# Optimization experiments

Measured on AMD Instinct MI355X. Metric: run time of the kernel, lower is better.

## Reference

```python
"""Hybrid decoder trunk: 4 layers of an interleaved + parallel hybrid with Hymba-style meta tokens.

Even layers: RG-LRU (Griffin) and chunked gated linear attention (GLA) run as parallel head
groups behind one combined input projection and one output projection. Odd layers: multi-head
latent attention (DeepSeek-V3 MLA) with a decoupled rotary key. Every branch is gated
Mamba-block style by a SiLU path of its own width. Pre-RMSNorm, plain residual adds, final RMSNorm.

Inputs : x (BATCH, SEQ, D_MODEL) float32, positions (BATCH, SEQ) int32, learned parameters.
Output : (BATCH, SEQ, D_MODEL); the 16 prepended meta tokens are dropped.
"""
import jax, jax.numpy as jnp
from jax import lax
import numpy as np

D_MODEL = 1024
BATCH = 8
SEQ = 2048
DEPTH = 4

N_META = 16
EPS = 1e-6
RNN_WIDTH = D_MODEL
RNN_BLOCKS = 8
RNN_BLOCK = RNN_WIDTH // RNN_BLOCKS
CONV_WIDTH = 4
RGLRU_C = 8.0
GLA_HEADS = 4
GLA_DK = D_MODEL // 2 // GLA_HEADS
GLA_DV = D_MODEL // GLA_HEADS
GLA_GATE_RANK = 16
GLA_TAU = 16.0
GLA_CHUNK = 64
MLA_HEADS = 16
MLA_NOPE = 64
MLA_ROPE = 32
MLA_V = 64
MLA_Q_RANK = D_MODEL // 2
MLA_KV_RANK = D_MODEL // 4
ROPE_BASE = 10000.0
Q_BLOCK = 128

N_AB = (DEPTH + 1) // 2
N_C = DEPTH // 2

EVEN_SPLITS = (RNN_WIDTH, RNN_WIDTH, GLA_HEADS * GLA_DK, GLA_HEADS * GLA_DK,
               GLA_HEADS * GLA_DV, GLA_GATE_RANK, GLA_HEADS * GLA_DV)
EVEN_IN = sum(EVEN_SPLITS)
EVEN_MIX = RNN_WIDTH + GLA_HEADS * GLA_DV
ODD_SPLITS = (MLA_Q_RANK, MLA_KV_RANK, MLA_ROPE, MLA_HEADS * MLA_V)
ODD_IN = sum(ODD_SPLITS)
ODD_MIX = MLA_HEADS * MLA_V


def _split(t, sizes):
    idx = np.cumsum(sizes)[:-1].tolist()
    return jnp.split(t, idx, axis=-1)


def rmsnorm(x, g):
    xf = x.astype(jnp.float32)
    y = xf * lax.rsqrt(jnp.mean(xf * xf, axis=-1, keepdims=True) + EPS)
    return (y * g.astype(jnp.float32)).astype(x.dtype)


def apply_rope(x, cos, sin):
    xf = x.astype(jnp.float32)
    x1, x2 = jnp.split(xf, 2, axis=-1)
    return jnp.concatenate([x1 * cos - x2 * sin, x2 * cos + x1 * sin], axis=-1).astype(x.dtype)


def causal_conv(x, w, b):
    T = x.shape[1]
    xp = jnp.pad(x, ((0, 0), (CONV_WIDTH - 1, 0), (0, 0)))
    y = xp[:, 0:T] * w[0]
    for k in range(1, CONV_WIDTH):
        y = y + xp[:, k:k + T] * w[k]
    return y + b


def rglru(x, gate_a_w, gate_a_b, gate_x_w, gate_x_b, lam):
    B, T, _ = x.shape
    xf = x.astype(jnp.float32)
    xb = xf.reshape(B, T, RNN_BLOCKS, RNN_BLOCK)
    r = jax.nn.sigmoid(jnp.einsum('btgi,gij->btgj', xb, gate_a_w.astype(jnp.float32)).reshape(B, T, RNN_WIDTH)
                       + gate_a_b.astype(jnp.float32))
    i = jax.nn.sigmoid(jnp.einsum('btgi,gij->btgj', xb, gate_x_w.astype(jnp.float32)).reshape(B, T, RNN_WIDTH)
                       + gate_x_b.astype(jnp.float32))
    log_a = -RGLRU_C * r * jax.nn.softplus(-lam.astype(jnp.float32))
    a = jnp.exp(log_a)
    u = jnp.sqrt(-jnp.expm1(2.0 * log_a)) * (i * xf)

    def combine(e1, e2):
        a1, b1 = e1
        a2, b2 = e2
        return a1 * a2, a2 * b1 + b2

    _, h = lax.associative_scan(combine, (a, u), axis=1)
    return h.astype(x.dtype)


def gla_chunked(q, k, v, log_alpha):
    B, T, H, DK = q.shape
    DV = v.shape[-1]
    dtype = v.dtype
    pad = (-N_META) % GLA_CHUNK
    padf = lambda t: jnp.pad(t.astype(jnp.float32), ((0, 0), (pad, 0), (0, 0), (0, 0)))
    q, k, v, la = padf(q), padf(k), padf(v), padf(log_alpha)
    Tp = T + pad
    N = Tp // GLA_CHUNK

    def chunks(t):
        return t.reshape(B, N, GLA_CHUNK, H, t.shape[-1]).transpose(1, 0, 3, 2, 4)

    q, k, v, la = chunks(q), chunks(k), chunks(v), chunks(la)
    b = jnp.cumsum(la, axis=3)
    b_last = b[:, :, :, -1:, :]
    q_dec = q * jnp.exp(b)
    k_inv = k * jnp.exp(-b)
    k_end = k * jnp.exp(b_last - b)
    causal = jnp.tril(jnp.ones((GLA_CHUNK, GLA_CHUNK), dtype=bool))
    s = jnp.where(causal, jnp.einsum('nbhcd,nbhsd->nbhcs', q_dec, k_inv), 0.0)
    o_intra = jnp.einsum('nbhcs,nbhse->nbhce', s, v)

    def step(S, inp):
        qd, ke, vv, bl = inp
        o = jnp.einsum('bhcd,bhde->bhce', qd, S)
        S = jnp.exp(bl)[:, :, 0, :, None] * S + jnp.einsum('bhcd,bhce->bhde', ke, vv)
        return S, o

    S0 = jnp.zeros((B, H, DK, DV), jnp.float32)
    _, o_inter = lax.scan(step, S0, (q_dec, k_end, v, b_last))
    o = (o_intra + o_inter).transpose(1, 0, 3, 2, 4).reshape(B, Tp, H, DV)[:, pad:]
    return o.astype(dtype)


def ab_mixer(h, w_in, conv_w, conv_b, gate_a_w, gate_a_b, gate_x_w, gate_x_b, lam,
             alpha_w, alpha_b, gla_norm, w_out):
    B, T, _ = h.shape
    xa, ga, q, k, v, ad, gb = _split(h @ w_in, EVEN_SPLITS)
    ya = rglru(causal_conv(xa, conv_w, conv_b), gate_a_w, gate_a_b, gate_x_w, gate_x_b, lam)
    ya = ya * jax.nn.silu(ga)
    q = q.reshape(B, T, GLA_HEADS, GLA_DK) * (GLA_DK ** -0.5)
    k = k.reshape(B, T, GLA_HEADS, GLA_DK)
    v = v.reshape(B, T, GLA_HEADS, GLA_DV)
    log_alpha = jax.nn.log_sigmoid((ad @ alpha_w + alpha_b).astype(jnp.float32)) / GLA_TAU
    log_alpha = log_alpha.reshape(B, T, GLA_HEADS, GLA_DK)
    ob = rmsnorm(gla_chunked(q, k, v, log_alpha), gla_norm).reshape(B, T, GLA_HEADS * GLA_DV)
    ob = ob * jax.nn.silu(gb)
    return jnp.concatenate([ya, ob], axis=-1) @ w_out


def causal_mla_attention(q_nope, q_rope, k_nope, k_rope, v):
    T = q_nope.shape[1]
    Tp = -(-T // Q_BLOCK) * Q_BLOCK
    padt = lambda t: jnp.pad(t, ((0, 0), (0, Tp - T)) + ((0, 0),) * (t.ndim - 2))
    q_nope, q_rope, k_nope, k_rope, v = map(padt, (q_nope, q_rope, k_nope, k_rope, v))
    scale = (MLA_NOPE + MLA_ROPE) ** -0.5
    outs = []
    for n in range(Tp // Q_BLOCK):
        q0, q1 = n * Q_BLOCK, (n + 1) * Q_BLOCK
        s = (jnp.einsum('bqhd,bkhd->bhqk', q_nope[:, q0:q1], k_nope[:, :q1])
             + jnp.einsum('bqhr,bkr->bhqk', q_rope[:, q0:q1], k_rope[:, :q1]))
        s = s.astype(jnp.float32) * scale
        qi = jnp.arange(q0, q1)[:, None]
        ki = jnp.arange(q1)[None, :]
        s = jnp.where(ki <= qi, s, -jnp.inf)
        p = jax.nn.softmax(s, axis=-1).astype(v.dtype)
        outs.append(jnp.einsum('bhqk,bkhd->bqhd', p, v[:, :q1]))
    return jnp.concatenate(outs, axis=1)[:, :T]


def mla_mixer(h, w_in, q_norm, w_q_up, kv_norm, w_kv_up, w_out, cos, sin):
    B, T, _ = h.shape
    cq, ckv, k_rope, gate = _split(h @ w_in, ODD_SPLITS)
    q = (rmsnorm(cq, q_norm) @ w_q_up).reshape(B, T, MLA_HEADS, MLA_NOPE + MLA_ROPE)
    q_nope, q_rope = q[..., :MLA_NOPE], q[..., MLA_NOPE:]
    kv = (rmsnorm(ckv, kv_norm) @ w_kv_up).reshape(B, T, MLA_HEADS, MLA_NOPE + MLA_V)
    k_nope, v = kv[..., :MLA_NOPE], kv[..., MLA_NOPE:]
    q_rope = apply_rope(q_rope, cos[:, :, None, :], sin[:, :, None, :])
    k_rope = apply_rope(k_rope, cos, sin)
    o = causal_mla_attention(q_nope, q_rope, k_nope, k_rope, v).reshape(B, T, ODD_MIX)
    return (o * jax.nn.silu(gate)) @ w_out


def setup_inputs(seed: int = 0) -> dict:
    key = jax.random.key(seed)
    ks = iter(jax.random.split(key, 32))
    nrm = lambda shape, scale: jax.random.normal(next(ks), shape, jnp.float32) * scale
    u = jax.random.uniform(next(ks), (N_AB, RNN_WIDTH), jnp.float32, 0.9, 0.999)
    s = u ** (1.0 / RGLRU_C)
    lam = jnp.log(s) - jnp.log1p(-s)
    return {
        "x": nrm((BATCH, SEQ, D_MODEL), 1.0),
        "positions": jnp.broadcast_to(jnp.arange(SEQ, dtype=jnp.int32)[None], (BATCH, SEQ)),
        "meta_tokens": nrm((N_META, D_MODEL), 1.0),
        "ab_norm": 1.0 + nrm((N_AB, D_MODEL), 0.1),
        "ab_w_in": nrm((N_AB, D_MODEL, EVEN_IN), D_MODEL ** -0.5),
        "ab_conv_w": nrm((N_AB, CONV_WIDTH, RNN_WIDTH), CONV_WIDTH ** -0.5),
        "ab_conv_b": nrm((N_AB, RNN_WIDTH), 0.01),
        "ab_gate_a_w": nrm((N_AB, RNN_BLOCKS, RNN_BLOCK, RNN_BLOCK), RNN_BLOCK ** -0.5),
        "ab_gate_a_b": nrm((N_AB, RNN_WIDTH), 0.01),
        "ab_gate_x_w": nrm((N_AB, RNN_BLOCKS, RNN_BLOCK, RNN_BLOCK), RNN_BLOCK ** -0.5),
        "ab_gate_x_b": nrm((N_AB, RNN_WIDTH), 0.01),
        "ab_lru_lambda": lam,
        "ab_alpha_w": nrm((N_AB, GLA_GATE_RANK, GLA_HEADS * GLA_DK), GLA_GATE_RANK ** -0.5),
        "ab_alpha_b": nrm((N_AB, GLA_HEADS * GLA_DK), 0.1),
        "ab_gla_norm": 1.0 + nrm((N_AB, GLA_DV), 0.1),
        "ab_w_out": nrm((N_AB, EVEN_MIX, D_MODEL), EVEN_MIX ** -0.5),
        "c_norm": 1.0 + nrm((N_C, D_MODEL), 0.1),
        "c_w_in": nrm((N_C, D_MODEL, ODD_IN), D_MODEL ** -0.5),
        "c_q_norm": 1.0 + nrm((N_C, MLA_Q_RANK), 0.1),
        "c_w_q_up": nrm((N_C, MLA_Q_RANK, MLA_HEADS * (MLA_NOPE + MLA_ROPE)), MLA_Q_RANK ** -0.5),
        "c_kv_norm": 1.0 + nrm((N_C, MLA_KV_RANK), 0.1),
        "c_w_kv_up": nrm((N_C, MLA_KV_RANK, MLA_HEADS * (MLA_NOPE + MLA_V)), MLA_KV_RANK ** -0.5),
        "c_w_out": nrm((N_C, ODD_MIX, D_MODEL), ODD_MIX ** -0.5),
        "final_norm": 1.0 + nrm((D_MODEL,), 0.1),
    }


def reference(x, positions, meta_tokens, ab_norm, ab_w_in, ab_conv_w, ab_conv_b, ab_gate_a_w,
              ab_gate_a_b, ab_gate_x_w, ab_gate_x_b, ab_lru_lambda, ab_alpha_w, ab_alpha_b,
              ab_gla_norm, ab_w_out, c_norm, c_w_in, c_q_norm, c_w_q_up, c_kv_norm, c_w_kv_up,
              c_w_out, final_norm):
    B = x.shape[0]
    meta = jnp.broadcast_to(meta_tokens.astype(x.dtype)[None], (B, N_META, D_MODEL))
    h = jnp.concatenate([meta, x], axis=1)
    meta_pos = jnp.broadcast_to(jnp.arange(N_META, dtype=positions.dtype)[None], (B, N_META))
    pos = jnp.concatenate([meta_pos, positions + N_META], axis=1)
    inv_freq = ROPE_BASE ** (-jnp.arange(0, MLA_ROPE, 2, dtype=jnp.float32) / MLA_ROPE)
    ang = pos.astype(jnp.float32)[..., None] * inv_freq
    cos, sin = jnp.cos(ang), jnp.sin(ang)
    for layer in range(DEPTH):
        j = layer // 2
        if layer % 2 == 0:
            h = h + ab_mixer(rmsnorm(h, ab_norm[j]), ab_w_in[j], ab_conv_w[j], ab_conv_b[j],
                             ab_gate_a_w[j], ab_gate_a_b[j], ab_gate_x_w[j], ab_gate_x_b[j],
                             ab_lru_lambda[j], ab_alpha_w[j], ab_alpha_b[j], ab_gla_norm[j],
                             ab_w_out[j])
        else:
            h = h + mla_mixer(rmsnorm(h, c_norm[j]), c_w_in[j], c_q_norm[j], c_w_q_up[j],
                              c_kv_norm[j], c_w_kv_up[j], c_w_out[j], cos, sin)
    h = rmsnorm(h, final_norm)
    return h[:, N_META:]
```

## Files before the change

kernel.hip:

```cpp
#include <hip/hip_runtime.h>
#include <hip/hip_cooperative_groups.h>
#include <cstdio>
#include <cmath>
namespace cg = cooperative_groups;

typedef unsigned short bf16_t;
typedef short bf16x8 __attribute__((ext_vector_type(8)));
typedef float f32x4 __attribute__((ext_vector_type(4)));
typedef unsigned u32x4 __attribute__((ext_vector_type(4)));
typedef unsigned u32x2 __attribute__((ext_vector_type(2)));

constexpr int T_ = 2064;
constexpr int M_ = 8 * T_;
constexpr int TP_ = 2112;
constexpr float EPS_ = 1e-6f;
constexpr int SMEM_BYTES = 75776;
constexpr float QSCALE_MLA = 0.10206207261596575f * 1.4426950408889634f;

constexpr size_t W_PER_J = 11796480;
constexpr size_t W_IN_E = 0, W_OUT_E = 5373952, W_IN_O = 7471104, W_Q = 9437184, W_KV = 10223616, W_O = 10747904;

struct Params {
  const float* x; const int* positions; const float* meta;
  const float *ab_norm, *ab_w_in, *ab_conv_w, *ab_conv_b, *ab_gate_a_w, *ab_gate_a_b, *ab_gate_x_w, *ab_gate_x_b,
// ... 54 lines not shown
  return __builtin_bit_cast(unsigned, r);
}
__device__ __forceinline__ f32x4 scale4(f32x4 a, float r) {
  asm volatile("" : "+v"(r));
  float x0 = a[0] * r, x1 = a[1] * r, x2 = a[2] * r, x3 = a[3] * r;
  asm volatile("" : "+v"(x0), "+v"(x1), "+v"(x2), "+v"(x3));
  return (f32x4){x0, x1, x2, x3};
}
__device__ __forceinline__ float bf2f(bf16_t v) { return __uint_as_float(((unsigned)v) << 16); }
__device__ __forceinline__ float bflo(unsigned v) { return __uint_as_float(v << 16); }
__device__ __forceinline__ float bfhi(unsigned v) { return __uint_as_float(v & 0xffff0000u); }
__device__ __forceinline__ bf16_t f2bf(float f) { return (bf16_t)(cvt_pk_bf16(f, 0.f) & 0xffffu); }
__device__ __forceinline__ float sigmoidf_(float x) { return __builtin_amdgcn_rcpf(1.f + __expf(-x)); }
__device__ __forceinline__ float siluf_(float x) { return x * __builtin_amdgcn_rcpf(1.f + __expf(-x)); }
__device__ __forceinline__ bf16x8 as_bf16x8(u32x4 v) { return __builtin_bit_cast(bf16x8, v); }
__device__ __forceinline__ int opaque_tid() { int t = threadIdx.x; asm volatile("" : "+v"(t)); return t; }
__device__ __forceinline__ int xcd_bid(int bid) { const int gpx = gridDim.x >> 3; return (bid & 7) * gpx + (bid >> 3); }
__device__ __forceinline__ int opaque_bid() { int t = blockIdx.x; asm volatile("" : "+s"(t)); return t; }
#define MFMA16(a, b, c) __builtin_amdgcn_mfma_f32_16x16x32_bf16((a), (b), (c), 0, 0, 0)

__shared__ __attribute__((aligned(16))) unsigned char smem[SMEM_BYTES + 16];

#define XB_TMO      128
#define XB_XCNT(j)  (256  + 64 * (j))
#define XB_XSUB(j)  (1280 + 64 * (j))
#define XB_XGEN(j)  (2304 + 64 * (j))
#define XB_TOP      3328
#define XB_TOPGEN   3392
#define XCD_BAR_WORDS 3456
#define XB_SPIN_CAP (1u << 18)
#define LAS __attribute__((address_space(3)))
constexpr size_t BAR_OFF = 260046848;

__device__ __forceinline__ unsigned xb_ld(unsigned* p)              { return __hip_atomic_load(p, __ATOMIC_RELAXED, __HIP_MEMORY_SCOPE_AGENT); }
__device__ __forceinline__ unsigned xb_add(unsigned* p, unsigned v) { return __hip_atomic_fetch_add(p, v, __ATOMIC_RELAXED, __HIP_MEMORY_SCOPE_AGENT); }
__device__ __forceinline__ unsigned xb_xcc_id() { return (unsigned)__builtin_amdgcn_s_getreg((3 << 11) | 20) & 0xFu; }
// ... 84 lines not shown
#pragma unroll
  for (int i = 0; i < 4; ++i) {
    const int c = tid + 256 * i;
    const int nl2 = c >> 4, kc = c & 15;
    float t[8];
#pragma unroll
    for (int jj = 0; jj < 8; ++jj) t[jj] = tl[(kc * 8 + jj) * 65 + nl2];
    u32x4 pk;
    pk.x = cvt_pk_bf16(t[0], t[1]); pk.y = cvt_pk_bf16(t[2], t[3]); pk.z = cvt_pk_bf16(t[4], t[5]); pk.w = cvt_pk_bf16(t[6], t[7]);
    *(u32x4*)(dst + (size_t)(n0 + nl2) * K + k0 + kc * 8) = pk;
  }
  __syncthreads();
}

__device__ __forceinline__ void phase_prologue(const Params& p, const WS& ws) {
  for (int id = opaque_bid(); id < 2880; id += gridDim.x) {
    const int j = id / 1440; int r = id - j * 1440;
    bf16_t* wb = ws.W + (size_t)j * W_PER_J;
    if (r < 656) convert_tile(p.ab_w_in + (size_t)j * 1024 * 5136, 1024, 5136, wb + W_IN_E, 0, p.ab_norm + j * 1024, r);
    else if ((r -= 656) < 256) convert_tile(p.ab_w_out + (size_t)j * 2048 * 1024, 2048, 1024, wb + W_OUT_E, 3, nullptr, r);
    else if ((r -= 256) < 240) convert_tile(p.c_w_in + (size_t)j * 1024 * 1824, 1024, 1824, wb + W_IN_O, 1, p.c_norm + j * 1024, r);
    else if ((r -= 240) < 96) convert_tile(p.c_w_q_up + (size_t)j * 512 * 1536, 512, 1536, wb + W_Q, 2, p.c_q_norm + j * 512, r);
    else if ((r -= 96) < 64) convert_tile(p.c_w_kv_up + (size_t)j * 256 * 2048, 256, 2048, wb + W_KV, 3, p.c_kv_norm + j * 256, r);
    else { r -= 64; convert_tile(p.c_w_out + (size_t)j * 1024 * 1024, 1024, 1024, wb + W_O, 3, nullptr, r); }
  }
  const size_t gtid = (size_t)opaque_bid() * 256 + opaque_tid(), gsz = (size_t)gridDim.x * 256;
  for (size_t idx0 = gtid; idx0 < (size_t)M_ * 256; idx0 += 4 * gsz) {
    float4 v4[4];
#pragma unroll
    for (int q = 0; q < 4; ++q) {
      const size_t idx = idx0 + q * gsz;
      v4[q] = make_float4(0.f, 0.f, 0.f, 0.f);
      if (idx < (size_t)M_ * 256) {
        const int row = (int)(idx >> 8), c4 = (int)(idx & 255);
        const int b = row / T_, t = row - b * T_;
        const float* src = t < 16 ? p.meta + (size_t)t * 1024 : p.x + ((size_t)b * 2048 + (t - 16)) * 1024;
        v4[q] = *(const float4*)(src + c4 * 4);
      }
    }
#pragma unroll
    for (int q = 0; q < 4; ++q) {
// ... 135 lines not shown
        u32x2 nh; nh.x = cvt_pk_bf16(h0, h1); nh.y = cvt_pk_bf16(h2, h3);
        u32x2 nl; nl.x = cvt_pk_bf16(h0 - bflo(nh.x), h1 - bfhi(nh.x)); nl.y = cvt_pk_bf16(h2 - bflo(nh.y), h3 - bfhi(nh.y));
        if (!dry) { *(u32x2*)(ws.HHI + off) = nh; *(u32x2*)(ws.HLO + off) = nl; }
      }
  }
}

__device__ __forceinline__ float sumsq8(bf16x8 v) {
  const u32x4 u = __builtin_bit_cast(u32x4, v);
  float s = 0.f, t;
  t = bflo(u.x); s += t * t; t = bfhi(u.x); s += t * t; t = bflo(u.y); s += t * t; t = bfhi(u.y); s += t * t;
  t = bflo(u.z); s += t * t; t = bfhi(u.z); s += t * t; t = bflo(u.w); s += t * t; t = bfhi(u.w); s += t * t;
  return s;
}
__device__ __forceinline__ void tile_of(int pos, int ntn, int& mt, int& nt) {
  const int full = 128 * ntn;
  if (pos < full) { const int panel = pos / (8 * ntn); const int rem = pos - panel * 8 * ntn; nt = rem >> 3; mt = panel * 8 + (rem & 7); }
  else { mt = 128; nt = pos - full; }
}
template <bool RS, int EPI, int TI>
__device__ __forceinline__ void gemm_stream(const WS& ws, const bf16_t* A0, const bf16_t* A1, int lda, int ktsplit, int kstride,
                                            const bf16_t* __restrict__ W, int K, float invK, int ntn, int ntiles, int bid, bool dry) {
  constexpr int BM = (TI == 5) ? 129 : 128;
  constexpr int ASTG = 16384;
  unsigned char* As = smem;
  unsigned char* Bs = smem + 2 * ASTG;
  float* rsl = (float*)(smem + 65536);
  int xbase = 66048;
  asm volatile("" : "+v"(xbase));
  unsigned char* Ax0 = smem + xbase;
  const int tid = opaque_tid(), lane = tid & 63, w = tid >> 6, wm = w >> 1, wn = w & 1, lr = lane & 15, lq = lane >> 4;
  const int G = gridDim.x;
  const int nk = K >> 6;
  if (bid < ntiles) {
    const int my_tiles = (ntiles - 1 - bid) / G + 1;
    const int last_id = bid + (my_tiles - 1) * G;
    const int S = my_tiles * nk;
    f32x4 acc[4][TI];
#pragma unroll
    for (int a = 0; a < 4; ++a)
#pragma unroll
      for (int b = 0; b < TI; ++b) acc[a][b] = (f32x4){0.f, 0.f, 0.f, 0.f};
    u32x4 ra0[4], rb0[4], ra1[4], rb1[4];
    u32x4 rx0 = (u32x4){0u, 0u, 0u, 0u}, rx1 = (u32x4){0u, 0u, 0u, 0u};
    float ss[5] = {0.f, 0.f, 0.f, 0.f, 0.f};
    int l_id = bid, l_kt = 0, c_id = bid, c_kt = 0, st_kt = 0;
    const int srow = tid >> 3;
    const int soff = srow * 128 + (((tid & 7) ^ (srow & 7)) << 4);

    auto issue = [&](u32x4 (&ra)[4], u32x4 (&rb)[4], u32x4& rx) {
      const int idc = l_id < last_id ? l_id : last_id;
      int mt, nt; tile_of(idc, ntn, mt, nt);
      const bf16_t* A = (l_kt < ktsplit) ? A0 : A1;
      const int kk = (l_kt < ktsplit) ? l_kt : l_kt - ktsplit;
      const bf16_t* ap = A + (size_t)(mt * BM + srow) * lda + kk * kstride + (tid & 7) * 8;
      const bf16_t* wp = W + (size_t)(nt * 128 + srow) * K + l_kt * 64 + (tid & 7) * 8;
#pragma unroll
      for (int i = 0; i < 4; ++i) {
        ra[i] = *(const u32x4*)(ap + (size_t)i * 32 * lda);
        rb[i] = *(const u32x4*)(wp + (size_t)i * 32 * K);
      }
      if (TI == 5) { if (srow == 0) rx = *(const u32x4*)(ap + (size_t)128 * lda); }
      if (++l_kt == nk) { l_kt = 0; l_id += G; }
    };
    auto store = [&](const u32x4 (&ra)[4], const u32x4 (&rb)[4], const u32x4& rx, int buf) {
#pragma unroll
      for (int i = 0; i < 4; ++i) {
        if (RS) ss[i] += sumsq8(__builtin_bit_cast(bf16x8, ra[i]));
        *(u32x4*)(As + buf * ASTG + i * 4096 + soff) = ra[i];
        *(u32x4*)(Bs + buf * 16384 + i * 4096 + soff) = rb[i];
      }
      if (TI == 5) {
        if (RS) ss[4] += sumsq8(__builtin_bit_cast(bf16x8, rx));
        if (srow == 0) *(u32x4*)(Ax0 + buf * 128 + ((tid & 7) << 4)) = rx;
      }
      if (RS) {
        if (++st_kt == nk) {
          st_kt = 0;
#pragma unroll
          for (int i = 0; i < TI; ++i) {
            float t = ss[i];
            t += __shfl_xor(t, 1); t += __shfl_xor(t, 2); t += __shfl_xor(t, 4);
            if ((tid & 7) == 0 && i < 4) rsl[srow + 32 * i] = rsqrtf(t * invK + EPS_);
            ss[i] = 0.f;
          }
        }
// ... 16 lines not shown
        if (TI == 5) xf[TI - 1] = *(const bf16x8*)(Ax + ((ks * 4 + lq) << 4));
#pragma unroll
        for (int ni = 0; ni < 4; ++ni)
#pragma unroll
          for (int ti = 0; ti < TI; ++ti) acc[ni][ti] = MFMA16(wf[ni], xf[ti], acc[ni][ti]);
      }
    };
    auto tile_end = [&]() {
      float rs[TI];
#pragma unroll
      for (int ti = 0; ti < TI; ++ti) rs[ti] = 1.f;
      if (RS) {
#pragma unroll
        for (int ti = 0; ti < TI; ++ti) rs[ti] = rsl[(ti < 4 ? wn * 64 + ti * 16 : 0) + lr];
      }
      int mt, nt; tile_of(c_id, ntn, mt, nt);
      gemm_epilogue<EPI, TI>(ws, acc, rs, mt * BM, nt * 128, wm, wn, lr, lq, dry);
#pragma unroll
      for (int a = 0; a < 4; ++a)
#pragma unroll
        for (int b = 0; b < TI; ++b) acc[a][b] = (f32x4){0.f, 0.f, 0.f, 0.f};
      c_id += G;
    };

    issue(ra0, rb0, rx0);
    issue(ra1, rb1, rx1);
    store(ra0, rb0, rx0, 0);
    __syncthreads();
#pragma unroll 1
    for (int s = 0; s < S; s += 2) {
      issue(ra0, rb0, rx0);
      compute(0);
// ... 156 lines not shown
      if (t >= 0) {
        qr[i] = *(const u32x4*)(ws.Q + (size_t)(b * T_ + t) * 512 + hd * 128 + ch * 8);
        kr[i] = *(const u32x4*)(ws.K + (size_t)(b * T_ + t) * 512 + hd * 128 + ch * 8);
      }
    }
    {
      const int row = tid >> 2, ch = tid & 3; const int t = tbase + row;
      vr = (u32x4){0, 0, 0, 0};
      if (t >= 0) vr = *(const u32x4*)(ws.V + (size_t)(b * T_ + t) * 1024 + hd * 256 + sl * 32 + ch * 8);
    }
    ebl[0] = BLp[c * 128 + 16 * (2 * w) + lr];
    ebl[1] = BLp[c * 128 + 16 * (2 * w + 1) + lr];
  };
  prefetch(0, qrA, krA, vrA, eblA);
  prefetch(1, qrB, krB, vrB, eblB);
  u32x2 opend[2]; float sqpend = 0.f; int tpend = -1;
  opend[0] = (u32x2){0u, 0u}; opend[1] = (u32x2){0u, 0u};
  auto flush_o = [&]() {
    if (tpend >= 0 && !dry) {
      const size_t row = (size_t)(b * T_ + tpend);
#pragma unroll
      for (int mt = 0; mt < 2; ++mt) *(u32x2*)(ws.V + row * 1024 + hd * 256 + sl * 32 + 16 * mt + 4 * lq) = opend[mt];
      if (lq == 0) ws.SSQ[row * 32 + hd * 8 + sl] = sqpend;
    }
  };
  auto body = [&](int c, u32x4 (&qr)[4], u32x4 (&kr)[4], u32x4& vr, float (&ebl)[2]) {
#pragma unroll
    for (int i = 0; i < 4; ++i) {
      const int ci = tid + 256 * i; const int row = ci >> 4, ch = ci & 15;
      *(u32x4*)(QDs + row * 136 + ch * 8) = qr[i];
// ... 87 lines not shown
#pragma unroll
      for (int mt = 0; mt < 2; ++mt) {
        sacc[mt][ntl] = scale4(sacc[mt][ntl], e);
#pragma unroll
        for (int jj = 0; jj < 4; ++jj) STs[(16 * mt + 4 * lq + jj) * 136 + 16 * (2 * w + ntl) + lr] = f2bf(sacc[mt][ntl][jj]);
      }
    }
    __syncthreads();
  };
#pragma unroll 1
  for (int c = 0; c < 33; c += 2) {
    body(c, qrA, krA, vrA, eblA);
    if (c + 1 < 33) body(c + 1, qrB, krB, vrB, eblB);
  }
  flush_o();
}

__device__ __forceinline__ void rglru_unit(const Params& p, const WS& ws, int j, int u, bool dry = false) {
  const int jq = u & 3, g = (u >> 2) & 7, b = u >> 5;
  bf16_t* XC = (bf16_t*)smem;
  bf16_t* WG = XC + 64 * 136;
  float* AUa = (float*)(smem + 34816);
  float* AUu = AUa + 64 * 33;
  float* SEGA = AUu + 64 * 33;
  float* SEGH = SEGA + 256;
  float* CARRY = SEGH + 256;
  const int tid = opaque_tid(), lane = tid & 63, w = tid >> 6, lr = lane & 15, lq = lane >> 4;
#pragma unroll 4
  for (int i = 0; i < 32; ++i) {
    const int e = tid + 256 * i;
// ... 118 lines not shown
      }
      if (ssg == 7) CARRY[sc] = h;
      ypend_t0 = t0;
    }
  };
#pragma unroll 1
  for (int tile = 0; tile < 33; tile += 2) {
    body(tile, xinA, gavA);
    if (tile + 1 < 33) body(tile + 1, xinB, gavB);
  }
  flush_y();
  __syncthreads();
}

__device__ __forceinline__ void phase_gla_norm(const Params& p, const WS& ws, int j) {
  const size_t gtid = (size_t)opaque_bid() * 256 + opaque_tid(), gsz = (size_t)gridDim.x * 256;
  const float* gn = p.ab_gla_norm + j * 256;
#pragma unroll 4
  for (size_t idx = gtid; idx < (size_t)M_ * 128; idx += gsz) {
    const size_t row = idx >> 7; const int c8 = (int)(idx & 127); const int hd = c8 >> 5; const int dv = (c8 & 31) * 8;
    const float4 s0 = *(const float4*)(ws.SSQ + row * 32 + hd * 8), s1 = *(const float4*)(ws.SSQ + row * 32 + hd * 8 + 4);
    const float ssum = (s0.x + s0.y + s0.z + s0.w) + (s1.x + s1.y + s1.z + s1.w);
    const float rstd = rsqrtf(ssum * (1.f / 256.f) + EPS_);
    const u32x4 ov = *(const u32x4*)(ws.V + row * 1024 + c8 * 8);
    const u32x4 gv = *(const u32x4*)(ws.GB + row * 1024 + c8 * 8);
    const float4 g0 = *(const float4*)(gn + dv), g1 = *(const float4*)(gn + dv + 4);
    float o[8] = {bflo(ov.x), bfhi(ov.x), bflo(ov.y), bfhi(ov.y), bflo(ov.z), bfhi(ov.z), bflo(ov.w), bfhi(ov.w)};
    const float gg[8] = {bflo(gv.x), bfhi(gv.x), bflo(gv.y), bfhi(gv.y), bflo(gv.z), bfhi(gv.z), bflo(gv.w), bfhi(gv.w)};
    const float nn[8] = {g0.x, g0.y, g0.z, g0.w, g1.x, g1.y, g1.z, g1.w};
#pragma unroll
    for (int e = 0; e < 8; ++e) o[e] = o[e] * rstd * nn[e] * siluf_(gg[e]);
// ... 161 lines not shown
#pragma unroll
      for (int mt = 0; mt < 4; ++mt) {
        const u32x2 gv = *(const u32x2*)(ws.GATE + row * 1024 + hd * 64 + 16 * mt + 4 * lq);
        const float o0 = oacc[mt][nt][0] * inv * siluf_(bflo(gv.x)), o1 = oacc[mt][nt][1] * inv * siluf_(bfhi(gv.x));
        const float o2 = oacc[mt][nt][2] * inv * siluf_(bflo(gv.y)), o3 = oacc[mt][nt][3] * inv * siluf_(bfhi(gv.y));
        u32x2 pk; pk.x = cvt_pk_bf16(o0, o1); pk.y = cvt_pk_bf16(o2, o3);
        if (!dry) *(u32x2*)(ws.QB + row * 1536 + hd * 96 + 16 * mt + 4 * lq) = pk;
      }
    }
  }
}

__device__ __forceinline__ void phase_final(const Params& p, const WS& ws) {
  const int tidf = opaque_tid();
  const int lane = tidf & 63;
  const int gw = opaque_bid() * 4 + (tidf >> 6), nw = gridDim.x * 4;
#pragma unroll 2
  for (int r = gw; r < 8 * 2048; r += nw) {
    const int b = r >> 11, s = r & 2047;
    const size_t hoff = (size_t)(b * T_ + 16 + s) * 1024;
    float4 v[4];
    float ssum = 0.f;
#pragma unroll
    for (int i = 0; i < 4; ++i) {
      const u32x2 hi = *(const u32x2*)(ws.HHI + hoff + i * 256 + lane * 4), lo = *(const u32x2*)(ws.HLO + hoff + i * 256 + lane * 4);
      v[i] = make_float4(bflo(hi.x) + bflo(lo.x), bfhi(hi.x) + bfhi(lo.x), bflo(hi.y) + bflo(lo.y), bfhi(hi.y) + bfhi(lo.y));
      ssum += v[i].x * v[i].x + v[i].y * v[i].y + v[i].z * v[i].z + v[i].w * v[i].w;
    }
#pragma unroll
    for (int o = 1; o < 64; o <<= 1) ssum += __shfl_xor(ssum, o);
    const float rstd = rsqrtf(ssum * (1.f / 1024.f) + EPS_);
#pragma unroll
    for (int i = 0; i < 4; ++i) {
      const float4 g = *(const float4*)(p.final_norm + i * 256 + lane * 4);
      float4 o; o.x = v[i].x * rstd * g.x; o.y = v[i].y * rstd * g.y; o.z = v[i].z * rstd * g.z; o.w = v[i].w * rstd * g.w;
      *(float4*)(p.out + (size_t)r * 1024 + i * 256 + lane * 4) = o;
    }
  }
}

__global__ void __launch_bounds__(256, 2) fwd_megakernel(Params p) {
  cg::grid_group grid = cg::this_grid();
  if (p.inv_freq[0] < 0.f) grid.sync();
  volatile LAS unsigned* xst = (volatile LAS unsigned*)(smem + SMEM_BYTES);
  if (threadIdx.x == 0) { xst[0] = 0u; xst[1] = 0u; xst[2] = 0u; xst[3] = 0u; }
  __syncthreads();
  const XcdBarrier xb = xcd_barrier_post((unsigned*)(p.ws + BAR_OFF), xst);
  {
    const WS ws = make_ws(p);
    phase_prologue(p, ws);
  }
  xcd_barrier(xb);
#pragma unroll 1
  for (int layer = 0; layer < 4; ++layer) {
    const int j = layer >> 1;
    if ((layer & 1) == 0) {
      {
        const WS ws = make_ws(p);
        const bf16_t* wb = ws.W + (size_t)j * W_PER_J;
#pragma unroll 1
        for (int rep = 0; rep < REP_GEMM; ++rep)
          gemm_stream<true, EPI_E1, 4>(ws, ws.HHI, nullptr, 1024, 1 << 30, 64, wb + W_IN_E, 1024, 1.f / 1024.f, 41, 129 * 41, xcd_bid(opaque_bid()), false);
      }
      xcd_barrier(xb);
      {
        const WS ws = make_ws(p);
#pragma unroll 1
        for (int u = opaque_bid(); u < 8 * 4 * 33 + 64; u += gridDim.x) {
          if (u < 64) conv_unit(p, ws, j, u); else gla_decay_unit(p, ws, j, u - 64);
        }
      }
      xcd_barrier(xb);
      {
#pragma unroll 1
        for (int rep = 0; rep < REP_E2; ++rep)
#pragma unroll 1
        for (int u = opaque_bid(); u < 512; u += gridDim.x) {
          if (u >= 256) { const WS ws = make_ws(p); rglru_unit(p, ws, j, u - 256, rep < REP_E2 - 1); }
          else { const WS ws = make_ws(p); gla_unit(p, ws, u, rep < REP_E2 - 1); }
        }
      }
      xcd_barrier(xb);
      {
        const WS ws = make_ws(p);
        phase_gla_norm(p, ws, j);
      }
      xcd_barrier(xb);
      {
        const WS ws = make_ws(p);
        const bf16_t* wb = ws.W + (size_t)j * W_PER_J;
#pragma unroll 1
        for (int rep = 0; rep < REP_GEMM; ++rep)
          gemm_stream<false, EPI_RES, 5>(ws, ws.GA, ws.V, 1024, 16, 64, wb + W_OUT_E, 2048, 0.f, 8, 128 * 8, xcd_bid(opaque_bid()), rep < REP_GEMM - 1);
      }
      xcd_barrier(xb);
    } else {
      {
        const WS ws = make_ws(p);
        const bf16_t* wb = ws.W + (size_t)j * W_PER_J;
#pragma unroll 1
        for (int rep = 0; rep < REP_GEMM; ++rep)
          gemm_stream<true, EPI_O1, 4>(ws, ws.HHI, nullptr, 1024, 1 << 30, 64, wb + W_IN_O, 1024, 1.f / 1024.f, 15, 129 * 15, xcd_bid(opaque_bid()), false);
      }
      xcd_barrier(xb);
      {
        const WS ws = make_ws(p);
        const bf16_t* wb = ws.W + (size_t)j * W_PER_J;
#pragma unroll 1
        for (int rep = 0; rep < REP_GEMM; ++rep) {
          gemm_stream<true, EPI_Q, 4>(ws, ws.CQ, nullptr, 512, 1 << 30, 64, wb + W_Q, 512, 1.f / 512.f, 12, 129 * 12, xcd_bid(opaque_bid()), false);
          gemm_stream<true, EPI_KV, 4>(ws, ws.CKV, nullptr, 256, 1 << 30, 64, wb + W_KV, 256, 1.f / 256.f, 16, 129 * 16, xcd_bid((opaque_bid() + (int)(gridDim.x >> 1)) % (int)gridDim.x), false);
        }
      }
      xcd_barrier(xb);
      {
        const WS ws = make_ws(p);
#pragma unroll 1
        for (int rep = 0; rep < REP_ATTN; ++rep)
#pragma unroll 1
        for (int r = 0, b0 = opaque_bid(); r * (int)gridDim.x < 17 * 128; ++r) {
          const int u = r * (int)gridDim.x + ((r & 1) ? (int)gridDim.x - 1 - b0 : b0);
          if (u < 17 * 128) attn_unit(ws, u, rep < REP_ATTN - 1);
          __syncthreads();
        }
      }
      xcd_barrier(xb);
      {
        const WS ws = make_ws(p);
        const bf16_t* wb = ws.W + (size_t)j * W_PER_J;
#pragma unroll 1
        for (int rep = 0; rep < REP_GEMM; ++rep)
          gemm_stream<false, EPI_RES, 5>(ws, ws.QB, nullptr, 1536, 1 << 30, 96, wb + W_O, 1024, 0.f, 8, 128 * 8, xcd_bid(opaque_bid()), rep < REP_GEMM - 1);
      }
      xcd_barrier(xb);
    }
  }
  {
    const WS ws = make_ws(p);
    phase_final(p, ws);
  }
}

extern "C" void kernel_launch(void* const* d_in, const int* in_sizes, int n_in, void* d_out, int out_size, void* d_ws,
                              size_t ws_size, hipStream_t stream) {
  static int grid_blocks = 0;
  if (!grid_blocks) {
    int dev = 0, cus = 0, per_cu = 0;
    hipGetDevice(&dev);
    hipDeviceGetAttribute(&cus, hipDeviceAttributeMultiprocessorCount, dev);
    hipOccupancyMaxActiveBlocksPerMultiprocessor(&per_cu, fwd_megakernel, 256, 0);
    if (per_cu < 1) per_cu = 1;
    if (per_cu > 2) per_cu = 2;
    grid_blocks = cus * per_cu;
  }
  Params p{};
  p.x = (const float*)d_in[0]; p.positions = (const int*)d_in[1]; p.meta = (const float*)d_in[2];
  p.ab_norm = (const float*)d_in[3]; p.ab_w_in = (const float*)d_in[4]; p.ab_conv_w = (const float*)d_in[5];
  p.ab_conv_b = (const float*)d_in[6]; p.ab_gate_a_w = (const float*)d_in[7]; p.ab_gate_a_b = (const float*)d_in[8];
  p.ab_gate_x_w = (const float*)d_in[9]; p.ab_gate_x_b = (const float*)d_in[10]; p.ab_lam = (const float*)d_in[11];
  p.ab_alpha_w = (const float*)d_in[12]; p.ab_alpha_b = (const float*)d_in[13]; p.ab_gla_norm = (const float*)d_in[14];
  p.ab_w_out = (const float*)d_in[15]; p.c_norm = (const float*)d_in[16]; p.c_w_in = (const float*)d_in[17];
  p.c_q_norm = (const float*)d_in[18]; p.c_w_q_up = (const float*)d_in[19]; p.c_kv_norm = (const float*)d_in[20];
  p.c_w_kv_up = (const float*)d_in[21]; p.c_w_out = (const float*)d_in[22]; p.final_norm = (const float*)d_in[23];
  p.out = (float*)d_out;
  p.ws = (unsigned char*)d_ws;
  for (int i = 0; i < 16; ++i) p.inv_freq[i] = (float)pow(10000.0, -(double)i / 16.0);
  hipMemsetAsync((unsigned char*)d_ws + BAR_OFF, 0, XCD_BAR_WORDS * 4, stream);
  void* args[] = {&p};
  hipError_t e = hipLaunchCooperativeKernel((void*)fwd_megakernel, dim3(grid_blocks), dim3(256), args, 0, stream);
  if (e != hipSuccess) fprintf(stderr, "cooperative launch failed: %s (grid %d)\n", hipGetErrorString(e), grid_blocks);
}
```

Before: 2.527 ms.

## Fuse two 256-thread blocks into one 512-thread block sharing weight tiles

Launches one 512-thread block per CU in place of two 256-thread blocks. Each half acts as a virtual block with its own shared-memory region, and in the GEMMs both halves share one weight (B) tile in LDS while processing adjacent row tiles. This roughly halves weight loads from global memory and LDS weight storage per token tile. A new gemm_wide path handles the wide even-layer input projection with 256x256 tiles, and a remainder mapping covers the leftover columns. Extra __syncthreads in attention and the larger blocks add synchronisation coupling between halves that used to run independently.

```diff
diff --git a/kernel.hip b/kernel.hip
--- a/kernel.hip
+++ b/kernel.hip
@@ -92,12 +92,17 @@
 __device__ __forceinline__ float sigmoidf_(float x) { return __builtin_amdgcn_rcpf(1.f + __expf(-x)); }
 __device__ __forceinline__ float siluf_(float x) { return x * __builtin_amdgcn_rcpf(1.f + __expf(-x)); }
 __device__ __forceinline__ bf16x8 as_bf16x8(u32x4 v) { return __builtin_bit_cast(bf16x8, v); }
-__device__ __forceinline__ int opaque_tid() { int t = threadIdx.x; asm volatile("" : "+v"(t)); return t; }
+__device__ __forceinline__ int half_id() { return __builtin_amdgcn_readfirstlane((int)(threadIdx.x >> 8)); }
+__device__ __forceinline__ int opaque_tid() { int t = threadIdx.x & 255; asm volatile("" : "+v"(t)); return t; }
+__device__ __forceinline__ int opaque_tid512() { int t = threadIdx.x; asm volatile("" : "+v"(t)); return t; }
 __device__ __forceinline__ int xcd_bid(int bid) { const int gpx = gridDim.x >> 3; return (bid & 7) * gpx + (bid >> 3); }
-__device__ __forceinline__ int opaque_bid() { int t = blockIdx.x; asm volatile("" : "+s"(t)); return t; }
+__device__ __forceinline__ int opaque_bid() { int t = blockIdx.x * 2 + half_id(); asm volatile("" : "+s"(t)); return t; }
+__device__ __forceinline__ int opaque_rbid() { int t = blockIdx.x; asm volatile("" : "+s"(t)); return t; }
+#define NVB ((int)gridDim.x * 2)
 #define MFMA16(a, b, c) __builtin_amdgcn_mfma_f32_16x16x32_bf16((a), (b), (c), 0, 0, 0)
 
-__shared__ __attribute__((aligned(16))) unsigned char smem[SMEM_BYTES + 16];
+__shared__ __attribute__((aligned(16))) unsigned char smem_all[2 * SMEM_BYTES + 16];
+#define smem (smem_all + half_id() * SMEM_BYTES)
 
 #define XB_TMO      128
 #define XB_XCNT(j)  (256  + 64 * (j))
@@ -212,7 +217,7 @@
 }
 
 __device__ __forceinline__ void phase_prologue(const Params& p, const WS& ws) {
-  for (int id = opaque_bid(); id < 2880; id += gridDim.x) {
+  for (int id = opaque_bid(); id < 2880; id += NVB) {
     const int j = id / 1440; int r = id - j * 1440;
     bf16_t* wb = ws.W + (size_t)j * W_PER_J;
     if (r < 656) convert_tile(p.ab_w_in + (size_t)j * 1024 * 5136, 1024, 5136, wb + W_IN_E, 0, p.ab_norm + j * 1024, r);
@@ -222,7 +227,7 @@
     else if ((r -= 96) < 64) convert_tile(p.c_w_kv_up + (size_t)j * 256 * 2048, 256, 2048, wb + W_KV, 3, p.c_kv_norm + j * 256, r);
     else { r -= 64; convert_tile(p.c_w_out + (size_t)j * 1024 * 1024, 1024, 1024, wb + W_O, 3, nullptr, r); }
   }
-  const size_t gtid = (size_t)opaque_bid() * 256 + opaque_tid(), gsz = (size_t)gridDim.x * 256;
+  const size_t gtid = (size_t)opaque_bid() * 256 + opaque_tid(), gsz = (size_t)NVB * 256;
   for (size_t idx0 = gtid; idx0 < (size_t)M_ * 256; idx0 += 4 * gsz) {
     float4 v4[4];
 #pragma unroll
@@ -388,22 +393,134 @@
   return s;
 }
 __device__ __forceinline__ void tile_of(int pos, int ntn, int& mt, int& nt) {
-  const int full = 128 * ntn;
+  const int full = 64 * ntn;
   if (pos < full) { const int panel = pos / (8 * ntn); const int rem = pos - panel * 8 * ntn; nt = rem >> 3; mt = panel * 8 + (rem & 7); }
-  else { mt = 128; nt = pos - full; }
-}
-template <bool RS, int EPI, int TI>
+  else { mt = 64; nt = pos - full; }
+}
+template <int EPI>
+__device__ __forceinline__ void gemm_wide(const WS& ws, const bf16_t* A, int lda, const bf16_t* __restrict__ W, int K, float invK,
+                                          int ntn, int ntiles, int bid) {
+  unsigned char* As = smem_all + half_id() * 32768;
+  unsigned char* Bs = smem_all + 65536;
+  float* rsl = (float*)(smem_all + 131072 + half_id() * 1024);
+  const int tid = opaque_tid(), lane = tid & 63, w = tid >> 6, wm = w >> 1, wn = w & 1, lr = lane & 15, lq = lane >> 4;
+  const int tid5 = opaque_tid512(), hh = half_id();
+  const int G = gridDim.x;
+  const int nk = K >> 6;
+  if (bid < ntiles) {
+    const int my_tiles = (ntiles - 1 - bid) / G + 1;
+    const int last_id = bid + (my_tiles - 1) * G;
+    const int S = my_tiles * nk;
+    f32x4 accA[4][4], accB[4][4];
+#pragma unroll
+    for (int a = 0; a < 4; ++a)
+#pragma unroll
+      for (int b = 0; b < 4; ++b) { accA[a][b] = (f32x4){0.f, 0.f, 0.f, 0.f}; accB[a][b] = (f32x4){0.f, 0.f, 0.f, 0.f}; }
+    u32x4 ra[4], rb[4];
+    float ss[4] = {0.f, 0.f, 0.f, 0.f};
+    int l_id = bid, l_kt = 0, c_id = bid, c_kt = 0, st_kt = 0;
+    const int srow = tid >> 3;
+    const int soff = srow * 128 + (((tid & 7) ^ (srow & 7)) << 4);
+    const int wrow = tid5 >> 3;
+    const int woff = wrow * 128 + (((tid5 & 7) ^ (wrow & 7)) << 4);
+    auto issue = [&]() {
+      const int idc = l_id < last_id ? l_id : last_id;
+      int mt, nt; tile_of(idc, ntn, mt, nt);
+      const int arow = mt * 256 + hh * 128 + srow;
+      const bf16_t* akb = A + l_kt * 64 + (tid & 7) * 8;
+      const bf16_t* wp = W + (size_t)(nt * 256 + wrow) * K + l_kt * 64 + (tid5 & 7) * 8;
+#pragma unroll
+      for (int i = 0; i < 4; ++i) {
+        int r = arow + 32 * i; r = r < M_ ? r : M_ - 1;
+        ra[i] = *(const u32x4*)(akb + (size_t)r * lda);
+        rb[i] = *(const u32x4*)(wp + (size_t)i * 64 * K);
+      }
+      if (++l_kt == nk) { l_kt = 0; l_id += G; }
+    };
+    auto store = [&](int buf) {
+#pragma unroll
+      for (int i = 0; i < 4; ++i) {
+        ss[i] += sumsq8(__builtin_bit_cast(bf16x8, ra[i]));
+        *(u32x4*)(As + buf * 16384 + i * 4096 + soff) = ra[i];
+        *(u32x4*)(Bs + buf * 32768 + i * 8192 + woff) = rb[i];
+      }
+      if (++st_kt == nk) {
+        st_kt = 0;
+#pragma unroll
+        for (int i = 0; i < 4; ++i) {
+          float t = ss[i];
+          t += __shfl_xor(t, 1); t += __shfl_xor(t, 2); t += __shfl_xor(t, 4);
+          if ((tid & 7) == 0) rsl[srow + 32 * i] = rsqrtf(t * invK + EPS_);
+          ss[i] = 0.f;
+        }
+      }
+    };
+    auto compute = [&](int buf) {
+      const unsigned char* Ab = As + buf * 16384 + (wn * 64 + lr) * 128;
+      const unsigned char* Bb = Bs + buf * 32768 + (wm * 64 + lr) * 128;
+#pragma unroll
+      for (int ks = 0; ks < 2; ++ks) {
+        const int sw = ((ks * 4 + lq) ^ (lr & 7)) << 4;
+        bf16x8 xf[4], wf[4];
+#pragma unroll
+        for (int i = 0; i < 4; ++i) { xf[i] = *(const bf16x8*)(Ab + i * 2048 + sw); wf[i] = *(const bf16x8*)(Bb + i * 2048 + sw); }
+#pragma unroll
+        for (int ni = 0; ni < 4; ++ni)
+#pragma unroll
+          for (int ti = 0; ti < 4; ++ti) accA[ni][ti] = MFMA16(wf[ni], xf[ti], accA[ni][ti]);
+#pragma unroll
+        for (int i = 0; i < 4; ++i) wf[i] = *(const bf16x8*)(Bb + 16384 + i * 2048 + sw);
+#pragma unroll
+        for (int ni = 0; ni < 4; ++ni)
+#pragma unroll
+          for (int ti = 0; ti < 4; ++ti) accB[ni][ti] = MFMA16(wf[ni], xf[ti], accB[ni][ti]);
+      }
+    };
+    auto tile_end = [&]() {
+      float rs[4];
+#pragma unroll
+      for (int ti = 0; ti < 4; ++ti) rs[ti] = rsl[wn * 64 + ti * 16 + lr];
+      int mt, nt; tile_of(c_id, ntn, mt, nt);
+      const int tokb = mt * 256 + hh * 128;
+      if (tokb < M_) {
+        gemm_epilogue<EPI, 4>(ws, accA, rs, tokb, nt * 256, wm, wn, lr, lq, false);
+        if (nt * 256 + 128 < 5248) gemm_epilogue<EPI, 4>(ws, accB, rs, tokb, nt * 256 + 128, wm, wn, lr, lq, false);
+      }
+#pragma unroll
+      for (int a = 0; a < 4; ++a)
+#pragma unroll
+        for (int b = 0; b < 4; ++b) { accA[a][b] = (f32x4){0.f, 0.f, 0.f, 0.f}; accB[a][b] = (f32x4){0.f, 0.f, 0.f, 0.f}; }
+      c_id += G;
+    };
+    issue();
+    store(0);
+    __syncthreads();
+#pragma unroll 1
+    for (int s = 0; s < S; ++s) {
+      issue();
+      compute(s & 1);
+      if (++c_kt == nk) { c_kt = 0; tile_end(); }
+      store((s + 1) & 1);
+      __syncthreads();
+    }
+  }
+  __syncthreads();
+}
+
+__device__ __forceinline__ void rem_tile(int pos, int& mt, int& nt) { if (pos < 65) { mt = pos; nt = 40; } else { mt = 64; nt = pos - 65; } }
+template <bool RS, int EPI, int TI, int TMAP = 0>
 __device__ __forceinline__ void gemm_stream(const WS& ws, const bf16_t* A0, const bf16_t* A1, int lda, int ktsplit, int kstride,
                                             const bf16_t* __restrict__ W, int K, float invK, int ntn, int ntiles, int bid, bool dry) {
-  constexpr int BM = (TI == 5) ? 129 : 128;
+  constexpr int BMH = (TI == 5) ? 129 : 128;
   constexpr int ASTG = 16384;
   unsigned char* As = smem;
-  unsigned char* Bs = smem + 2 * ASTG;
+  unsigned char* Bs = smem_all + 2 * ASTG;
   float* rsl = (float*)(smem + 65536);
   int xbase = 66048;
   asm volatile("" : "+v"(xbase));
   unsigned char* Ax0 = smem + xbase;
   const int tid = opaque_tid(), lane = tid & 63, w = tid >> 6, wm = w >> 1, wn = w & 1, lr = lane & 15, lq = lane >> 4;
+  const int tid5 = opaque_tid512(), hh = half_id();
   const int G = gridDim.x;
   const int nk = K >> 6;
   if (bid < ntiles) {
@@ -415,35 +532,41 @@
     for (int a = 0; a < 4; ++a)
 #pragma unroll
       for (int b = 0; b < TI; ++b) acc[a][b] = (f32x4){0.f, 0.f, 0.f, 0.f};
-    u32x4 ra0[4], rb0[4], ra1[4], rb1[4];
+    u32x4 ra0[4], rb0[2], ra1[4], rb1[2];
     u32x4 rx0 = (u32x4){0u, 0u, 0u, 0u}, rx1 = (u32x4){0u, 0u, 0u, 0u};
     float ss[5] = {0.f, 0.f, 0.f, 0.f, 0.f};
     int l_id = bid, l_kt = 0, c_id = bid, c_kt = 0, st_kt = 0;
     const int srow = tid >> 3;
     const int soff = srow * 128 + (((tid & 7) ^ (srow & 7)) << 4);
 
-    auto issue = [&](u32x4 (&ra)[4], u32x4 (&rb)[4], u32x4& rx) {
+    const int wrow = tid5 >> 3;
+    const int woff = wrow * 128 + (((tid5 & 7) ^ (wrow & 7)) << 4);
+    auto issue = [&](u32x4 (&ra)[4], u32x4 (&rb)[2], u32x4& rx) {
       const int idc = l_id < last_id ? l_id : last_id;
-      int mt, nt; tile_of(idc, ntn, mt, nt);
+      int mt, nt; if (TMAP == 1) rem_tile(idc, mt, nt); else tile_of(idc, ntn, mt, nt);
       const bf16_t* A = (l_kt < ktsplit) ? A0 : A1;
       const int kk = (l_kt < ktsplit) ? l_kt : l_kt - ktsplit;
-      const bf16_t* ap = A + (size_t)(mt * BM + srow) * lda + kk * kstride + (tid & 7) * 8;
-      const bf16_t* wp = W + (size_t)(nt * 128 + srow) * K + l_kt * 64 + (tid & 7) * 8;
+      const int arow = mt * 2 * BMH + hh * BMH + srow;
+      const bf16_t* akb = A + kk * kstride + (tid & 7) * 8;
+      const bf16_t* wp = W + (size_t)(nt * 128 + wrow) * K + l_kt * 64 + (tid5 & 7) * 8;
 #pragma unroll
       for (int i = 0; i < 4; ++i) {
-        ra[i] = *(const u32x4*)(ap + (size_t)i * 32 * lda);
-        rb[i] = *(const u32x4*)(wp + (size_t)i * 32 * K);
-      }
-      if (TI == 5) { if (srow == 0) rx = *(const u32x4*)(ap + (size_t)128 * lda); }
+        int r = arow + 32 * i; r = r < M_ ? r : M_ - 1;
+        ra[i] = *(const u32x4*)(akb + (size_t)r * lda);
+      }
+#pragma unroll
+      for (int i = 0; i < 2; ++i) rb[i] = *(const u32x4*)(wp + (size_t)i * 64 * K);
+      if (TI == 5) { if (srow == 0) rx = *(const u32x4*)(akb + (size_t)(arow + 128) * lda); }
       if (++l_kt == nk) { l_kt = 0; l_id += G; }
     };
-    auto store = [&](const u32x4 (&ra)[4], const u32x4 (&rb)[4], const u32x4& rx, int buf) {
+    auto store = [&](const u32x4 (&ra)[4], const u32x4 (&rb)[2], const u32x4& rx, int buf) {
 #pragma unroll
       for (int i = 0; i < 4; ++i) {
         if (RS) ss[i] += sumsq8(__builtin_bit_cast(bf16x8, ra[i]));
         *(u32x4*)(As + buf * ASTG + i * 4096 + soff) = ra[i];
-        *(u32x4*)(Bs + buf * 16384 + i * 4096 + soff) = rb[i];
-      }
+      }
+#pragma unroll
+      for (int i = 0; i < 2; ++i) *(u32x4*)(Bs + buf * 16384 + i * 8192 + woff) = rb[i];
       if (TI == 5) {
         if (RS) ss[4] += sumsq8(__builtin_bit_cast(bf16x8, rx));
         if (srow == 0) *(u32x4*)(Ax0 + buf * 128 + ((tid & 7) << 4)) = rx;
@@ -490,8 +613,9 @@
 #pragma unroll
         for (int ti = 0; ti < TI; ++ti) rs[ti] = rsl[(ti < 4 ? wn * 64 + ti * 16 : 0) + lr];
       }
-      int mt, nt; tile_of(c_id, ntn, mt, nt);
-      gemm_epilogue<EPI, TI>(ws, acc, rs, mt * BM, nt * 128, wm, wn, lr, lq, dry);
+      int mt, nt; if (TMAP == 1) rem_tile(c_id, mt, nt); else tile_of(c_id, ntn, mt, nt);
+      const int tokb = mt * 2 * BMH + hh * BMH;
+      if (tokb < M_) gemm_epilogue<EPI, TI>(ws, acc, rs, tokb, nt * 128, wm, wn, lr, lq, dry);
 #pragma unroll
       for (int a = 0; a < 4; ++a)
 #pragma unroll
@@ -678,6 +802,7 @@
   };
   prefetch(0, qrA, krA, vrA, eblA);
   prefetch(1, qrB, krB, vrB, eblB);
+  __syncthreads();
   u32x2 opend[2]; float sqpend = 0.f; int tpend = -1;
   opend[0] = (u32x2){0u, 0u}; opend[1] = (u32x2){0u, 0u};
   auto flush_o = [&]() {
@@ -795,6 +920,7 @@
     if (c + 1 < 33) body(c + 1, qrB, krB, vrB, eblB);
   }
   flush_o();
+  __syncthreads();
 }
 
 __device__ __forceinline__ void rglru_unit(const Params& p, const WS& ws, int j, int u, bool dry = false) {
@@ -943,7 +1069,7 @@
 }
 
 __device__ __forceinline__ void phase_gla_norm(const Params& p, const WS& ws, int j) {
-  const size_t gtid = (size_t)opaque_bid() * 256 + opaque_tid(), gsz = (size_t)gridDim.x * 256;
+  const size_t gtid = (size_t)opaque_bid() * 256 + opaque_tid(), gsz = (size_t)NVB * 256;
   const float* gn = p.ab_gla_norm + j * 256;
 #pragma unroll 4
   for (size_t idx = gtid; idx < (size_t)M_ * 128; idx += gsz) {
@@ -1135,7 +1261,7 @@
 __device__ __forceinline__ void phase_final(const Params& p, const WS& ws) {
   const int tidf = opaque_tid();
   const int lane = tidf & 63;
-  const int gw = opaque_bid() * 4 + (tidf >> 6), nw = gridDim.x * 4;
+  const int gw = opaque_bid() * 4 + (tidf >> 6), nw = NVB * 4;
 #pragma unroll 2
   for (int r = gw; r < 8 * 2048; r += nw) {
     const int b = r >> 11, s = r & 2047;
@@ -1160,10 +1286,10 @@
   }
 }
 
-__global__ void __launch_bounds__(256, 2) fwd_megakernel(Params p) {
+__global__ void __launch_bounds__(512, 2) fwd_megakernel(Params p) {
   cg::grid_group grid = cg::this_grid();
   if (p.inv_freq[0] < 0.f) grid.sync();
-  volatile LAS unsigned* xst = (volatile LAS unsigned*)(smem + SMEM_BYTES);
+  volatile LAS unsigned* xst = (volatile LAS unsigned*)(smem_all + 2 * SMEM_BYTES);
   if (threadIdx.x == 0) { xst[0] = 0u; xst[1] = 0u; xst[2] = 0u; xst[3] = 0u; }
   __syncthreads();
   const XcdBarrier xb = xcd_barrier_post((unsigned*)(p.ws + BAR_OFF), xst);
@@ -1181,13 +1307,14 @@
         const bf16_t* wb = ws.W + (size_t)j * W_PER_J;
 #pragma unroll 1
         for (int rep = 0; rep < REP_GEMM; ++rep)
-          gemm_stream<true, EPI_E1, 4>(ws, ws.HHI, nullptr, 1024, 1 << 30, 64, wb + W_IN_E, 1024, 1.f / 1024.f, 41, 129 * 41, xcd_bid(opaque_bid()), false);
+          { gemm_wide<EPI_E1>(ws, ws.HHI, 1024, wb + W_IN_E, 1024, 1.f / 1024.f, 20, 64 * 20, xcd_bid(opaque_rbid()));
+            gemm_stream<true, EPI_E1, 4, 1>(ws, ws.HHI, nullptr, 1024, 1 << 30, 64, wb + W_IN_E, 1024, 1.f / 1024.f, 41, 105, opaque_rbid(), false); }
       }
       xcd_barrier(xb);
       {
         const WS ws = make_ws(p);
 #pragma unroll 1
-        for (int u = opaque_bid(); u < 8 * 4 * 33 + 64; u += gridDim.x) {
+        for (int u = opaque_bid(); u < 8 * 4 * 33 + 64; u += NVB) {
           if (u < 64) conv_unit(p, ws, j, u); else gla_decay_unit(p, ws, j, u - 64);
         }
       }
@@ -1196,9 +1323,9 @@
 #pragma unroll 1
         for (int rep = 0; rep < REP_E2; ++rep)
 #pragma unroll 1
-        for (int u = opaque_bid(); u < 512; u += gridDim.x) {
-          if (u >= 256) { const WS ws = make_ws(p); rglru_unit(p, ws, j, u - 256, rep < REP_E2 - 1); }
-          else { const WS ws = make_ws(p); gla_unit(p, ws, u, rep < REP_E2 - 1); }
+        for (int u = opaque_bid(); u < 512; u += NVB) {
+          if (u & 1) { const WS ws = make_ws(p); rglru_unit(p, ws, j, u >> 1, rep < REP_E2 - 1); }
+          else { const WS ws = make_ws(p); gla_unit(p, ws, u >> 1, rep < REP_E2 - 1); }
         }
       }
       xcd_barrier(xb);
@@ -1212,7 +1339,7 @@
         const bf16_t* wb = ws.W + (size_t)j * W_PER_J;
 #pragma unroll 1
         for (int rep = 0; rep < REP_GEMM; ++rep)
-          gemm_stream<false, EPI_RES, 5>(ws, ws.GA, ws.V, 1024, 16, 64, wb + W_OUT_E, 2048, 0.f, 8, 128 * 8, xcd_bid(opaque_bid()), rep < REP_GEMM - 1);
+          gemm_stream<false, EPI_RES, 5>(ws, ws.GA, ws.V, 1024, 16, 64, wb + W_OUT_E, 2048, 0.f, 8, 64 * 8, xcd_bid(opaque_rbid()), rep < REP_GEMM - 1);
       }
       xcd_barrier(xb);
     } else {
@@ -1221,7 +1348,7 @@
         const bf16_t* wb = ws.W + (size_t)j * W_PER_J;
 #pragma unroll 1
         for (int rep = 0; rep < REP_GEMM; ++rep)
-          gemm_stream<true, EPI_O1, 4>(ws, ws.HHI, nullptr, 1024, 1 << 30, 64, wb + W_IN_O, 1024, 1.f / 1024.f, 15, 129 * 15, xcd_bid(opaque_bid()), false);
+          gemm_stream<true, EPI_O1, 4>(ws, ws.HHI, nullptr, 1024, 1 << 30, 64, wb + W_IN_O, 1024, 1.f / 1024.f, 15, 65 * 15, xcd_bid(opaque_rbid()), false);
       }
       xcd_barrier(xb);
       {
@@ -1229,8 +1356,8 @@
         const bf16_t* wb = ws.W + (size_t)j * W_PER_J;
 #pragma unroll 1
         for (int rep = 0; rep < REP_GEMM; ++rep) {
-          gemm_stream<true, EPI_Q, 4>(ws, ws.CQ, nullptr, 512, 1 << 30, 64, wb + W_Q, 512, 1.f / 512.f, 12, 129 * 12, xcd_bid(opaque_bid()), false);
-          gemm_stream<true, EPI_KV, 4>(ws, ws.CKV, nullptr, 256, 1 << 30, 64, wb + W_KV, 256, 1.f / 256.f, 16, 129 * 16, xcd_bid((opaque_bid() + (int)(gridDim.x >> 1)) % (int)gridDim.x), false);
+          gemm_stream<true, EPI_Q, 4>(ws, ws.CQ, nullptr, 512, 1 << 30, 64, wb + W_Q, 512, 1.f / 512.f, 12, 65 * 12, xcd_bid(opaque_rbid()), false);
+          gemm_stream<true, EPI_KV, 4>(ws, ws.CKV, nullptr, 256, 1 << 30, 64, wb + W_KV, 256, 1.f / 256.f, 16, 65 * 16, xcd_bid((opaque_rbid() + (int)(gridDim.x >> 1)) % (int)gridDim.x), false);
         }
       }
       xcd_barrier(xb);
@@ -1239,8 +1366,8 @@
 #pragma unroll 1
         for (int rep = 0; rep < REP_ATTN; ++rep)
 #pragma unroll 1
-        for (int r = 0, b0 = opaque_bid(); r * (int)gridDim.x < 17 * 128; ++r) {
-          const int u = r * (int)gridDim.x + ((r & 1) ? (int)gridDim.x - 1 - b0 : b0);
+        for (int r = 0, b0 = opaque_bid(); r * NVB < 17 * 128; ++r) {
+          const int u = r * NVB + ((r & 1) ? NVB - 1 - b0 : b0);
           if (u < 17 * 128) attn_unit(ws, u, rep < REP_ATTN - 1);
           __syncthreads();
         }
@@ -1251,7 +1378,7 @@
         const bf16_t* wb = ws.W + (size_t)j * W_PER_J;
 #pragma unroll 1
         for (int rep = 0; rep < REP_GEMM; ++rep)
-          gemm_stream<false, EPI_RES, 5>(ws, ws.QB, nullptr, 1536, 1 << 30, 96, wb + W_O, 1024, 0.f, 8, 128 * 8, xcd_bid(opaque_bid()), rep < REP_GEMM - 1);
+          gemm_stream<false, EPI_RES, 5>(ws, ws.QB, nullptr, 1536, 1 << 30, 96, wb + W_O, 1024, 0.f, 8, 64 * 8, xcd_bid(opaque_rbid()), rep < REP_GEMM - 1);
       }
       xcd_barrier(xb);
     }
@@ -1269,9 +1396,8 @@
     int dev = 0, cus = 0, per_cu = 0;
     hipGetDevice(&dev);
     hipDeviceGetAttribute(&cus, hipDeviceAttributeMultiprocessorCount, dev);
-    hipOccupancyMaxActiveBlocksPerMultiprocessor(&per_cu, fwd_megakernel, 256, 0);
-    if (per_cu < 1) per_cu = 1;
-    if (per_cu > 2) per_cu = 2;
+    hipOccupancyMaxActiveBlocksPerMultiprocessor(&per_cu, fwd_megakernel, 512, 0);
+    per_cu = 1;
     grid_blocks = cus * per_cu;
   }
   Params p{};
@@ -1288,6 +1414,6 @@
   for (int i = 0; i < 16; ++i) p.inv_freq[i] = (float)pow(10000.0, -(double)i / 16.0);
   hipMemsetAsync((unsigned char*)d_ws + BAR_OFF, 0, XCD_BAR_WORDS * 4, stream);
   void* args[] = {&p};
-  hipError_t e = hipLaunchCooperativeKernel((void*)fwd_megakernel, dim3(grid_blocks), dim3(256), args, 0, stream);
+  hipError_t e = hipLaunchCooperativeKernel((void*)fwd_megakernel, dim3(grid_blocks), dim3(512), args, 0, stream);
   if (e != hipSuccess) fprintf(stderr, "cooperative launch failed: %s (grid %d)\n", hipGetErrorString(e), grid_blocks);
 }
```

Result: no change. 2.491 ms (-1.4%).
